# Kernel optimization log

Hardware: AMD Instinct MI355X
Metric: run time of the kernel (lower is better)

The kernel has to match this reference:

```python
"""Two-layer hybrid decoder trunk with parallel head groups (Hymba-style).

Each layer runs one pre-RMSNorm mixer sub-layer. A single combined input
projection feeds two head groups that read the same normalised input:
  * GLA group  : 4 heads of gated linear attention (key dim 64, value dim 128),
                 low-rank data-dependent forget gate, chunked causal form.
  * RWKV group : 8 heads of RWKV-7 time mixing (head size 64) with data-dependent
                 decay and the generalised delta-rule vector-valued state update.
Each group's output is multiplied by a SiLU gate path of its width (taken from
the same input projection). The gated outputs are concatenated (512 + 512 =
1024 mixing width) and sent through one output projection, then a plain
residual add. A final RMSNorm closes the trunk.

Inputs:  x (BATCH, SEQ, D_MODEL) float32 plus per-layer parameters stacked on a
         leading DEPTH axis.
Output:  (BATCH, SEQ, D_MODEL).
"""
import jax, jax.numpy as jnp
from jax import lax
import numpy as np

D_MODEL = 1024
BATCH = 2
SEQ = 8192
DEPTH = 2

D_MIX = D_MODEL
NORM_EPS = 1e-6

GLA_HEADS = 4
GLA_DK = 64
GLA_DV = 128
GLA_KW = GLA_HEADS * GLA_DK
GLA_VW = GLA_HEADS * GLA_DV
GLA_GATE_RANK = 16
GLA_TAU = 16.0
GLA_CHUNK = 64

RWKV_HEAD = 64
RWKV_W = D_MIX - GLA_VW
RWKV_HEADS = RWKV_W // RWKV_HEAD
RWKV_DECAY_RANK = 64
RWKV_A_RANK = 64
RWKV_GN_EPS = 64e-5

GLA_SPLITS = (GLA_KW, GLA_KW, GLA_VW, GLA_GATE_RANK, GLA_VW)
RWKV_SHIFT_SPLITS = (RWKV_W, RWKV_W, RWKV_W, RWKV_DECAY_RANK, RWKV_A_RANK)
GLA_IN = sum(GLA_SPLITS)
RWKV_SHIFT_W = sum(RWKV_SHIFT_SPLITS)
RWKV_IN = RWKV_SHIFT_W + RWKV_W
IN_WIDTH = GLA_IN + RWKV_IN


def _split(t, sizes):
    idx = np.cumsum(np.array(sizes))[:-1].tolist()
    return jnp.split(t, idx, axis=-1)


def _rmsnorm(x, w):
    xf = x.astype(jnp.float32)
    y = xf * lax.rsqrt(jnp.mean(xf * xf, axis=-1, keepdims=True) + NORM_EPS)
    return (y * w.astype(jnp.float32)).astype(x.dtype)


def _gla_chunked(q, k, v, log_a):
    """Causal gated linear attention, chunked form.
    q, k, log_a: (B, T, H, DK) float32; v: (B, T, H, DV). Returns (B, T, H, DV).
    S_t = diag(a_t) S_{t-1} + k_t^T v_t ;  o_t = q_t S_t."""
    B, T, H, DK = q.shape
    DV = v.shape[-1]
    C = GLA_CHUNK
    N = T // C

    def to_chunks(t):
        return t.reshape(B, N, C, H, t.shape[-1]).transpose(1, 0, 3, 2, 4)

    qc, kc, vc, gc = to_chunks(q), to_chunks(k), to_chunks(v), to_chunks(log_a)
    b = jnp.cumsum(gc, axis=3)
    b_last = b[:, :, :, -1:, :]
    q_in = qc * jnp.exp(b)
    k_in = kc * jnp.exp(-b)
    k_st = kc * jnp.exp(b_last - b)
    causal = jnp.tril(jnp.ones((C, C), dtype=bool))
    scores = jnp.einsum('nbhid,nbhjd->nbhij', q_in, k_in)
    scores = jnp.where(causal, scores, 0.0)
    o_intra = jnp.einsum('nbhij,nbhjv->nbhiv', scores, vc)
    d_state = jnp.einsum('nbhjd,nbhjv->nbhdv', k_st, vc)
    chunk_decay = jnp.exp(b_last[:, :, :, 0, :])

    def step(S, inp):
        dS, dec = inp
        return S * dec[..., None] + dS, S

    S0 = jnp.zeros((B, H, DK, DV), jnp.float32)
    _, S_prev = lax.scan(step, S0, (d_state, chunk_decay))
    o_inter = jnp.einsum('nbhid,nbhdv->nbhiv', q_in, S_prev)
    o = o_intra + o_inter
    return o.transpose(1, 0, 3, 2, 4).reshape(B, T, H, DV)


def _rwkv7_scan(r, decay, k, v, kk, a):
    """RWKV-7 generalised delta rule. All inputs (B, T, H, N) float32.
    S_t = S_{t-1} (diag(w_t) - kk_t^T (a_t * kk_t)) + v_t^T k_t ;  y_t = S_t r_t.
    S is (value dim, key dim)."""
    B, T, H, N = r.shape

    def step(S, inp):
        r_t, w_t, k_t, v_t, kk_t, a_t = inp
        sa = jnp.einsum('bhvk,bhk->bhv', S, -kk_t)
        S = (S * w_t[:, :, None, :]
             + sa[..., None] * (kk_t * a_t)[:, :, None, :]
             + v_t[..., None] * k_t[:, :, None, :])
        y = jnp.einsum('bhvk,bhk->bhv', S, r_t)
        return S, y

    xs = tuple(t.transpose(1, 0, 2, 3) for t in (r, decay, k, v, kk, a))
    S0 = jnp.zeros((B, H, N, N), jnp.float32)
    _, y = lax.scan(step, S0, xs)
    return y.transpose(1, 0, 2, 3)


def _hybrid_layer(x, norm_w, w_in, gla_gate_up, gla_gate_bias, gla_norm_w,
                  rwkv_mu, rwkv_w0, rwkv_w_up, rwkv_a0, rwkv_a_up, rwkv_k_k,
                  rwkv_k_a, rwkv_r_k, rwkv_ln_w, rwkv_ln_b, w_out):
    B, T, _ = x.shape
    f32 = jnp.float32
    h = _rmsnorm(x, norm_w)
    u = (h @ w_in).astype(f32)
    gla_u, rwkv_u = u[..., :GLA_IN], u[..., GLA_IN:]

    gq, gk, gv, glr, gg = _split(gla_u, GLA_SPLITS)
    log_a = jax.nn.log_sigmoid(glr @ gla_gate_up.astype(f32) + gla_gate_bias.astype(f32)) / GLA_TAU
    q = gq.reshape(B, T, GLA_HEADS, GLA_DK) * (GLA_DK ** -0.5)
    k = gk.reshape(B, T, GLA_HEADS, GLA_DK)
    v = gv.reshape(B, T, GLA_HEADS, GLA_DV)
    o = _gla_chunked(q, k, v, log_a.reshape(B, T, GLA_HEADS, GLA_DK))
    o = o * lax.rsqrt(jnp.mean(o * o, axis=-1, keepdims=True) + NORM_EPS) * gla_norm_w.astype(f32)
    gla_out = o.reshape(B, T, GLA_VW) * jax.nn.silu(gg)

    shifted_cols = rwkv_u[..., :RWKV_SHIFT_W]
    rg = rwkv_u[..., RWKV_SHIFT_W:]
    prev = jnp.pad(shifted_cols, ((0, 0), (1, 0), (0, 0)))[:, :-1]
    mixed = shifted_cols + (prev - shifted_cols) * rwkv_mu.astype(f32)
    r, rk, rv, wl, al = _split(mixed, RWKV_SHIFT_SPLITS)
    w = -jax.nn.softplus(-(rwkv_w0.astype(f32) + jnp.tanh(wl) @ rwkv_w_up.astype(f32))) - 0.5
    decay = jnp.exp(-jnp.exp(w))
    a = jax.nn.sigmoid(rwkv_a0.astype(f32) + al @ rwkv_a_up.astype(f32))
    kk = (rk * rwkv_k_k.astype(f32)).reshape(B, T, RWKV_HEADS, RWKV_HEAD)
    kk = kk / jnp.maximum(jnp.linalg.norm(kk, axis=-1, keepdims=True), 1e-12)
    rk = rk * (1.0 + (a - 1.0) * rwkv_k_a.astype(f32))
    hs = (B, T, RWKV_HEADS, RWKV_HEAD)
    r_h, k_h, v_h = r.reshape(hs), rk.reshape(hs), rv.reshape(hs)
    y = _rwkv7_scan(r_h, decay.reshape(hs), k_h, v_h, kk, a.reshape(hs))
    mu = jnp.mean(y, axis=-1, keepdims=True)
    var = jnp.mean(jnp.square(y - mu), axis=-1, keepdims=True)
    y = ((y - mu) * lax.rsqrt(var + RWKV_GN_EPS)).reshape(B, T, RWKV_W)
    y = y * rwkv_ln_w.astype(f32) + rwkv_ln_b.astype(f32)
    bonus = jnp.sum(r_h * k_h * rwkv_r_k.astype(f32), axis=-1, keepdims=True) * v_h
    rwkv_out = (y + bonus.reshape(B, T, RWKV_W)) * jax.nn.silu(rg)

    merged = jnp.concatenate([gla_out, rwkv_out], axis=-1).astype(x.dtype)
    return x + merged @ w_out


def setup_inputs(seed: int = 0) -> dict:
    key = jax.random.key(seed)
    ks = jax.random.split(key, 20)
    n = jax.random.normal
    L = DEPTH
    return {
        "x": n(ks[0], (BATCH, SEQ, D_MODEL), jnp.float32),
        "norm_w": 1.0 + 0.05 * n(ks[1], (L, D_MODEL), jnp.float32),
        "w_in": n(ks[2], (L, D_MODEL, IN_WIDTH), jnp.float32) * D_MODEL ** -0.5,
        "gla_gate_up": n(ks[3], (L, GLA_GATE_RANK, GLA_KW), jnp.float32) * GLA_GATE_RANK ** -0.5,
        "gla_gate_bias": 0.1 * n(ks[4], (L, GLA_KW), jnp.float32),
        "gla_norm_w": 1.0 + 0.05 * n(ks[5], (L, GLA_DV), jnp.float32),
        "rwkv_mu": jax.random.uniform(ks[6], (L, RWKV_SHIFT_W), jnp.float32),
        "rwkv_w0": jax.random.uniform(ks[7], (L, RWKV_W), jnp.float32, -6.0, -1.0),
        "rwkv_w_up": 0.1 * n(ks[8], (L, RWKV_DECAY_RANK, RWKV_W), jnp.float32),
        "rwkv_a0": 0.1 * n(ks[9], (L, RWKV_W), jnp.float32),
        "rwkv_a_up": 0.1 * n(ks[10], (L, RWKV_A_RANK, RWKV_W), jnp.float32),
        "rwkv_k_k": 0.85 + 0.05 * n(ks[11], (L, RWKV_W), jnp.float32),
        "rwkv_k_a": 1.0 + 0.05 * n(ks[12], (L, RWKV_W), jnp.float32),
        "rwkv_r_k": 0.1 * n(ks[13], (L, RWKV_HEADS, RWKV_HEAD), jnp.float32),
        "rwkv_ln_w": 1.0 + 0.05 * n(ks[14], (L, RWKV_W), jnp.float32),
        "rwkv_ln_b": 0.02 * n(ks[15], (L, RWKV_W), jnp.float32),
        "w_out": n(ks[16], (L, D_MIX, D_MODEL), jnp.float32) * D_MIX ** -0.5,
        "final_norm_w": 1.0 + 0.05 * n(ks[17], (D_MODEL,), jnp.float32),
    }


def reference(x, norm_w, w_in, gla_gate_up, gla_gate_bias, gla_norm_w, rwkv_mu,
              rwkv_w0, rwkv_w_up, rwkv_a0, rwkv_a_up, rwkv_k_k, rwkv_k_a,
              rwkv_r_k, rwkv_ln_w, rwkv_ln_b, w_out, final_norm_w):
    for l in range(DEPTH):
        x = _hybrid_layer(x, norm_w[l], w_in[l], gla_gate_up[l], gla_gate_bias[l],
                          gla_norm_w[l], rwkv_mu[l], rwkv_w0[l], rwkv_w_up[l],
                          rwkv_a0[l], rwkv_a_up[l], rwkv_k_k[l], rwkv_k_a[l],
                          rwkv_r_k[l], rwkv_ln_w[l], rwkv_ln_b[l], w_out[l])
    return _rmsnorm(x, final_norm_w)
```

## Files before the change

kernel.hip:

```cpp
#include <hip/hip_runtime.h>
#include <hip/hip_cooperative_groups.h>
#include <cstdio>
#include <cstdint>
namespace cg = cooperative_groups;
namespace pg8 {
#define PG8_LAS __attribute__((address_space(3)))
typedef unsigned short bf16_t;
typedef short bf16x8 __attribute__((ext_vector_type(8)));
typedef float f32x4 __attribute__((ext_vector_type(4)));
typedef unsigned u32x4 __attribute__((ext_vector_type(4)));
constexpr int BM = 256, BK = 64, HALF = 128, HTB = HALF * BK * 2  , STAGE_BYTES = 8 * HTB, NXCD = 8, WGM = 8;

__host__ __device__ __forceinline__ int lds_byte(int r, int c) { const int st = (r >> 4) * 2 + (c >> 5), rr = r & 15, cc = c & 31, ob = rr * 64 + cc * 2; return st * 1024 + (ob ^ (((ob >> 9) & 1) << 5)); }
__host__ __device__ __forceinline__ void stage_rc(int b, int& R, int& C) { const int st = b / 1024, sb = b % 1024, swz = sb ^ (((sb >> 9) & 1) << 5); R = (st >> 1) * 16 + swz / 64; C = (st & 1) * 32 + (swz % 64) / 2; }
__host__ __device__ __forceinline__ int perm32(int rho) { const int n = rho >> 4, i = rho & 15; return 8 * (i >> 2) + 4 * n + (i & 3); }

struct Unit { int pm, pn; };
struct Gemm { const bf16_t* A; const bf16_t* Bt; int M, N, K; };

struct StaticOrder {
    int nM, nN, nwg, G, c;
    __host__ __device__ void init(int M, int N, int G_, int c_) { nM = M / BM; nN = N / BM; nwg = nM * nN; G = G_; c = c_; }
    __host__ __device__ bool next(int i, Unit& u) const {
        const long L = (long)i * G + c; if (L >= nwg) return false;
// ... 304 lines not shown
    for (int it = first; it < ntiles; it += stride) {
        const int kb = it / nblk, nb = it % nblk;
        scr[kr * 65 + 4 * nq] = v0.x; scr[kr * 65 + 4 * nq + 1] = v0.y; scr[kr * 65 + 4 * nq + 2] = v0.z; scr[kr * 65 + 4 * nq + 3] = v0.w;
        scr[(32 + kr) * 65 + 4 * nq] = v1.x; scr[(32 + kr) * 65 + 4 * nq + 1] = v1.y; scr[(32 + kr) * 65 + 4 * nq + 2] = v1.z; scr[(32 + kr) * 65 + 4 * nq + 3] = v1.w;
        const int nx = it + stride; v0 = (f32x4){0.f, 0.f, 0.f, 0.f}; v1 = v0;
        if (nx < ntiles) { const int kb2 = nx / nblk, nb2 = nx % nblk, n = 64 * nb2 + 4 * nq; if (n < N) { v0 = *(const f32x4*)(W + (size_t)(64 * kb2 + kr) * N + n); v1 = *(const f32x4*)(W + (size_t)(64 * kb2 + 32 + kr) * N + n); } }
        LBAR();
        { const int n = tid >> 3, kc = tid & 7; const float* sp = scr + (8 * kc) * 65 + n; float o[8];
#pragma unroll
          for (int j = 0; j < 8; ++j) o[j] = sp[j * 65];
          *(v4u*)(WT + (size_t)(64 * nb + n) * K + 64 * kb + 8 * kc) = pack8(o); }
        LBAR();
    }
}
__device__ __forceinline__ void rms_row(const float* xrow, const float* w, bf16* obf, float* of32, int lane) {
    const f32x4* xr = (const f32x4*)xrow + lane; const f32x4* wr = (const f32x4*)w + lane;
    f32x4 v[4]; float s = 0.f;
#pragma unroll
    for (int j = 0; j < 4; ++j) { v[j] = xr[64 * j]; s += (v[j].x * v[j].x + v[j].y * v[j].y) + (v[j].z * v[j].z + v[j].w * v[j].w); }
    const float rs = rsqrtf(wave_sum(s) * (1.f / D) + 1e-6f);
#pragma unroll
    for (int j = 0; j < 4; ++j) { const f32x4 ww = wr[64 * j]; f32x4 o = v[j] * rs * ww;
        if (of32) ((f32x4*)of32 + lane)[64 * j] = o;
        else ((unsigned long long*)obf + lane)[64 * j] = (unsigned long long)pk2(o.x, o.y) | ((unsigned long long)pk2(o.z, o.w) << 32); }
}

constexpr int PITCH = 72, FP = 68, TP = 20;
constexpr int OFF_TW = 0, OFF_AL = 9216, OFF_ARK = 18432, OFF_XA = 27648, OFF_XW = 45056, OFF_AT = 63488, OFF_RT = 72704, OFF_BH = 81920, OFF_KH = 91136,
              OFF_BBT = 100352, OFF_KBT = 109568, OFF_VT = 118784, OFF_TII = 128000, OFF_TOT = 133120, OFF_BC = 135168;
constexpr int OFF_AAK = OFF_TW, OFF_ARB = OFF_AL, OFF_AAB = OFF_XA, OFF_XT = OFF_XW;
constexpr size_t WS_MC = 112 * MiB, WS_NC = 120 * MiB, WS_PP = 136 * MiB, WS_Y0 = 144 * MiB, WS_S0 = 160 * MiB, WS_DEC = 168 * MiB, WS_BON2 = 169 * MiB, WS_UPT = 170 * MiB;
constexpr int NUNIT = 1024;

__device__ __forceinline__ f32x4 mma2(const bf16* Arow, const bf16* Brow, f32x4 acc) {
    acc = __builtin_amdgcn_mfma_f32_16x16x32_bf16(*(const bf16x8*)(Arow), *(const bf16x8*)(Brow), acc, 0, 0, 0);
    acc = __builtin_amdgcn_mfma_f32_16x16x32_bf16(*(const bf16x8*)(Arow + 32), *(const bf16x8*)(Brow + 32), acc, 0, 0, 0);
    return acc;
}

__device__ __forceinline__ void r1_phase(CArgs& a, int l, unsigned char* L, int tid0) {
    asm volatile("" : "+v"(tid0));
    const int wave = __builtin_amdgcn_readfirstlane(tid0 >> 6);
    const bf16* U = (const bf16*)(a.ws + WS_U);
    bf16* TW = (bf16*)(L + OFF_TW); bf16* ALm = (bf16*)(L + OFF_AL); bf16* ARK = (bf16*)(L + OFF_ARK); bf16* AAK = (bf16*)(L + OFF_AAK); bf16* ARB = (bf16*)(L + OFF_ARB);
    float* XA = (float*)(L + OFF_XA); float* XW = (float*)(L + OFF_XW); float* AAB = (float*)(L + OFF_AAB); bf16* XT = (bf16*)(L + OFF_XT);
    bf16* AT = (bf16*)(L + OFF_AT); bf16* RT = (bf16*)(L + OFF_RT); bf16* BH = (bf16*)(L + OFF_BH); bf16* KH = (bf16*)(L + OFF_KH);
    bf16* BBT = (bf16*)(L + OFF_BBT); bf16* KBT = (bf16*)(L + OFF_KBT); bf16* VT = (bf16*)(L + OFF_VT);
    float* TII = (float*)(L + OFF_TII); float* TOT = (float*)(L + OFF_TOT); float* BC = (float*)(L + OFF_BC);
    const bf16* UPT = (const bf16*)(a.ws + WS_UPT) + (size_t)l * 2 * 512 * 64;
    const float* mu = a.in[6] + l * 1664;
    float* WTS = (float*)(L + 135424);
    int hl = -1;
    v4u Pc0, Pc1, Pp0, Pp1, Lrc, Lkc, Lvc, Lrp, Lkp, Lvp; bf16x8 wfa0, wfa1;
#define R1_ISSUE(u_) do { const int lr_ = 64 * ((u_) >> 3) + (tid >> 3); const bf16* ub_ = U + (size_t)lr_ * NPAD; const bf16* up_ = ub_ + C_WL + 16 * (tid & 7); const bf16* uq_ = ub_ + 64 * ((u_) & 7) + 8 * (tid & 7); \
        Pc0 = *(const v4u*)up_; Pc1 = *(const v4u*)(up_ + 8); Lrc = *(const v4u*)(uq_ + C_R); Lkc = *(const v4u*)(uq_ + C_K); Lvc = *(const v4u*)(uq_ + C_V); \
        Pp0 = (v4u){0u, 0u, 0u, 0u}; Pp1 = Pp0; Lrp = Pp0; Lkp = Pp0; Lvp = Pp0; \
        if (lr_ > 0) { Pp0 = *(const v4u*)(up_ - NPAD); Pp1 = *(const v4u*)(up_ - NPAD + 8); Lrp = *(const v4u*)(uq_ + C_R - NPAD); Lkp = *(const v4u*)(uq_ + C_K - NPAD); Lvp = *(const v4u*)(uq_ + C_V - NPAD); } } while (0)
#pragma unroll 1
    for (int unit = blockIdx.x; unit < NUNIT; unit += gridDim.x) {
        int tid = tid0; asm volatile("" : "+v"(tid));
        const int lane = tid & 63, g = lane >> 4, c16 = lane & 15;
        const int ch = unit >> 3, h = unit & 7;
        if (h != hl) { hl = h; LBAR();
            if (tid < 64) { const int c = l * 512 + 64 * h + tid; WTS[tid] = a.in[7][c]; WTS[64 + tid] = a.in[9][c]; WTS[128 + tid] = a.in[11][c]; WTS[192 + tid] = a.in[12][c]; WTS[256 + tid] = a.in[13][c];
                WTS[320 + tid] = mu[64 * h + tid]; WTS[384 + tid] = mu[512 + 64 * h + tid]; WTS[448 + tid] = mu[1024 + 64 * h + tid]; }
            else if (tid < 192) WTS[512 + tid - 64] = mu[1536 + tid - 64];
// ... 35 lines not shown
                lw[i] = -0.60653065971f * sigm(xw); av[i] = sigm(xa);
                r[i] = rc[i] + (rp[i] - rc[i]) * WTS[320 + d0 + i]; const float k = kc[i] + (kp[i] - kc[i]) * WTS[384 + d0 + i]; v[i] = vc[i] + (vp[i] - vc[i]) * WTS[448 + d0 + i];
                kk[i] = k * kkp[i]; nn += kk[i] * kk[i];
                kq[i] = k * (1.f + (av[i] - 1.f) * kap[i]); bon += r[i] * kq[i] * rkp[i];
            }
            nn += __shfl_xor(nn, 1); nn += __shfl_xor(nn, 2); nn += __shfl_xor(nn, 4);
            bon += __shfl_xor(bon, 1); bon += __shfl_xor(bon, 2); bon += __shfl_xor(bon, 4);
            const float inv = __builtin_amdgcn_rsqf(fmaxf(nn, 1e-24f));
#pragma unroll
            for (int i = 0; i < 8; ++i) { const float kn = kk[i] * inv; al[i] = -kn; be[i] = av[i] * kn; XW[t * FP + d0 + i] = lw[i]; }
            if (dg == 0) ((float*)(a.ws + WS_BON2))[lr * 8 + h] = bon;
        }
        LBAR();
        {
            const int d = tid & 63, tb = tid >> 6; float p[8]; float run = 0.f;
#pragma unroll
            for (int i = 0; i < 8; ++i) { run += XW[(8 * tb + i) * FP + d]; p[i] = run; }
            TOT[tb * 64 + d] = run;
            LBAR();
            float off = 0.f;
#pragma unroll
            for (int j = 0; j < 8; ++j) off += (j < tb) ? TOT[j * 64 + d] : 0.f;
#pragma unroll
            for (int i = 0; i < 8; ++i) XW[(8 * tb + i) * FP + d] = off + p[i];
            if (tb == 7) BC[d] = off + run;
        }
        LBAR();
        {
            float at[8], rt[8], bh[8], kh[8];
#pragma unroll
            for (int i = 0; i < 8; ++i) { const float b = XW[t * FP + d0 + i], bc = BC[d0 + i];
                const float eb = __expf(b), enb = __expf(-b), ebp = __expf(b - lw[i]), ebc = __expf(bc - b);
                at[i] = al[i] * ebp; rt[i] = r[i] * eb; bh[i] = be[i] * enb; kh[i] = kq[i] * enb;
                BBT[(d0 + i) * PITCH + t] = (bf16)f2bf(be[i] * ebc); KBT[(d0 + i) * PITCH + t] = (bf16)f2bf(kq[i] * ebc); VT[(d0 + i) * PITCH + t] = (bf16)f2bf(v[i]); }
            *(v4u*)(AT + t * PITCH + d0) = pack8(at); *(v4u*)(RT + t * PITCH + d0) = pack8(rt); *(v4u*)(BH + t * PITCH + d0) = pack8(bh); *(v4u*)(KH + t * PITCH + d0) = pack8(kh);
        }
        asm volatile("" ::: "memory");
        if (unit + (int)gridDim.x < NUNIT) R1_ISSUE(unit + (int)gridDim.x);
        LBAR();
        {
            const int q = wave >> 1, mh = wave & 1;
            const bf16* As = (q < 2) ? AT : RT; const bf16* Bs = (q & 1) ? KH : BH;
#pragma unroll
            for (int t2 = 0; t2 < 2; ++t2) { const int tt = 2 * mh + t2; const int tcol = 16 * tt + c16;
#pragma unroll
                for (int jt = 0; jt < 4; ++jt) {
                    f32x4 acc = {0.f, 0.f, 0.f, 0.f};
                    if (jt <= tt) { acc = mma2(Bs + (16 * jt + c16) * PITCH + 8 * g, As + tcol * PITCH + 8 * g, acc);
#pragma unroll
                        for (int j = 0; j < 4; ++j) { const int jj = 16 * jt + 4 * g + j; const bool keep = (q < 2) ? (jj < tcol) : (jj <= tcol); if (!keep) acc[j] = 0.f; } }
                    if (q == 0) *(f32x4*)(AAB + tcol * FP + 16 * jt + 4 * g) = acc;
                    else { bf16* dst = (q == 1 ? AAK : (q == 2 ? ARB : ARK)); *(v2u*)(dst + tcol * PITCH + 16 * jt + 4 * g) = pack4(acc); }
                } }
        }
        LBAR();
        f32x4 Z[4];
        {
            if (wave == 0) { const int i = g; float Tc[16];
#pragma unroll
                for (int tr = 0; tr < 16; ++tr) { float s0 = (c16 == tr) ? 1.f : 0.f, s1 = 0.f, s2 = 0.f, s3 = 0.f; const float* ar = AAB + (16 * i + tr) * FP + 16 * i;
#pragma unroll
                    for (int j = 0; j < 16; j += 4) { if (j < tr) s0 += ar[j] * Tc[j]; if (j + 1 < tr) s1 += ar[j + 1] * Tc[j + 1]; if (j + 2 < tr) s2 += ar[j + 2] * Tc[j + 2]; if (j + 3 < tr) s3 += ar[j + 3] * Tc[j + 3]; }
                    const float sv = (s0 + s1) + (s2 + s3); Tc[tr] = sv; TII[(i * 16 + tr) * TP + c16] = sv; } }
            if (wave < 4) {
#pragma unroll
                for (int i = 0; i < 4; ++i)
#pragma unroll
                    for (int j = 0; j < 4; ++j) Z[i][j] = bf2f(AT[(16 * i + 4 * g + j) * PITCH + 16 * wave + c16]);
            } else {
#pragma unroll
                for (int i = 0; i < 4; ++i) { f32x4 acc = {0.f, 0.f, 0.f, 0.f}; Z[i] = mma2(AAK + (16 * i + c16) * PITCH + 8 * g, VT + (16 * (wave - 4) + c16) * PITCH + 8 * g, acc); }
            }
        }
        LBAR();
        {
            f32x4 X[4];
#pragma unroll
            for (int i = 0; i < 4; ++i) { f32x4 z = Z[i];
#pragma unroll
                for (int kb = 0; kb < 4; ++kb) if (kb < i) { const f32x4 av = *(const f32x4*)(AAB + (16 * i + c16) * FP + 16 * kb + 4 * g);
#pragma unroll
                    for (int s = 0; s < 4; ++s) z = __builtin_amdgcn_mfma_f32_16x16x4f32(av[s], X[kb][s], z, 0, 0, 0); }
                const f32x4 tv = *(const f32x4*)(TII + (i * 16 + c16) * TP + 4 * g); f32x4 x = {0.f, 0.f, 0.f, 0.f};
#pragma unroll
                for (int s = 0; s < 4; ++s) x = __builtin_amdgcn_mfma_f32_16x16x4f32(tv[s], z[s], x, 0, 0, 0);
                X[i] = x; }
#pragma unroll
            for (int i = 0; i < 4; ++i) *(v2u*)(XT + (16 * wave + c16) * PITCH + 16 * i + 4 * g) = pack4(X[i]);
        }
        LBAR();
        {
            const int q = wave >> 1, hh = wave & 1;
            bf16* MCg = (bf16*)(a.ws + WS_MC) + (size_t)unit * 4096; float* NCg = (float*)(a.ws + WS_NC) + (size_t)unit * 4096;
            bf16* PPg = (bf16*)(a.ws + WS_PP) + (size_t)unit * 4096; bf16* Y0g = (bf16*)(a.ws + WS_Y0) + (size_t)unit * 4096;
#pragma unroll
            for (int t2 = 0; t2 < 2; ++t2) { const int ti = 2 * hh + t2;
#pragma unroll
                for (int tj = 0; tj < 4; ++tj) { f32x4 acc = {0.f, 0.f, 0.f, 0.f}; const int cc = 16 * tj + c16, rr = 16 * ti + 4 * g;
                    if (q == 0) { acc = mma2(XT + (16 * ti + c16) * PITCH + 8 * g, BBT + cc * PITCH + 8 * g, acc); *(v2u*)(MCg + cc * 64 + (ti >> 1) * 32 + g * 8 + (ti & 1) * 4) = pack4(acc); }
                    else if (q == 1) { acc = mma2(BBT + (16 * ti + c16) * PITCH + 8 * g, XT + (64 + cc) * PITCH + 8 * g, acc); acc = mma2(KBT + (16 * ti + c16) * PITCH + 8 * g, VT + cc * PITCH + 8 * g, acc);
                        *(f32x4*)(NCg + cc * 64 + rr) = acc; }
                    else if (q == 2) { acc = mma2(XT + (16 * ti + c16) * PITCH + 8 * g, ARB + cc * PITCH + 8 * g, acc);
                        const v2u rv = *(const v2u*)(RT + cc * PITCH + rr); acc[0] += bf2f(rv.x & 0xffffu); acc[1] += bf2f(rv.x >> 16); acc[2] += bf2f(rv.y & 0xffffu); acc[3] += bf2f(rv.y >> 16);
                        *(v2u*)(PPg + cc * 64 + rr) = pack4(acc); }
                    else { acc = mma2(XT + (64 + 16 * ti + c16) * PITCH + 8 * g, ARB + cc * PITCH + 8 * g, acc); acc = mma2(VT + (16 * ti + c16) * PITCH + 8 * g, ARK + cc * PITCH + 8 * g, acc);
                        *(v2u*)(Y0g + cc * 64 + rr) = pack4(acc); }
                } }
            if (tid < 64) ((float*)(a.ws + WS_DEC))[unit * 64 + tid] = __expf(BC[tid]);
        }
        LBAR();
    }
}

#define LAS3 __attribute__((address_space(3)))
constexpr int R2_SLOT = 12544, R2_NS = 11, R2_FLAGS = R2_SLOT * R2_NS;
__device__ __forceinline__ void r2_scan(CArgs& a, int chain, unsigned char* L, int tid) {
    asm volatile("" : "+v"(tid));
    const int lane = tid & 63, wave = __builtin_amdgcn_readfirstlane(tid >> 6);
    const int h = chain >> 2, e0 = 16 * (chain & 3), g = lane >> 4, c16 = lane & 15;
    volatile LAS3 unsigned* flg = (volatile LAS3 unsigned*)(LAS3 unsigned char*)(L + R2_FLAGS);
    if (tid < 32) flg[tid] = 0u;
    if (tid >= 64 && tid < 64 + R2_NS) *(volatile LAS3 unsigned*)(LAS3 unsigned char*)(L + (tid - 64) * R2_SLOT + 12288 + 252) = 0xffffffffu;
    __syncthreads();
    const bf16* MC = (const bf16*)(a.ws + WS_MC); const float* NC = (const float*)(a.ws + WS_NC); const float* DEC = (const float*)(a.ws + WS_DEC);
    if (wave != 0) {
        int mco[8], nco[4];
#pragma unroll
        for (int q = 0; q < 8; ++q) { const int pos = 64 * q + lane, row = pos >> 3, kc = (pos & 7) ^ (row & 7); mco[q] = row * 64 + kc * 8; }
#pragma unroll
        for (int q = 0; q < 4; ++q) { const int pos = 64 * q + lane, e = pos >> 4, dc = (pos & 15) ^ e; nco[q] = (e0 + e) * 64 + dc * 4; }
#pragma unroll 1
        for (int c = wave - 1; c < 128; c += 7) {
            while ((int)flg[16] < c - (R2_NS - 1)) __builtin_amdgcn_s_sleep(1);
            LAS3 unsigned char* slot = (LAS3 unsigned char*)(L + (c % R2_NS) * R2_SLOT);
            const size_t unit = (size_t)c * 8 + h;
#pragma unroll
            for (int q = 0; q < 8; ++q) __builtin_amdgcn_global_load_lds((const unsigned*)(MC + unit * 4096 + mco[q]), (LAS3 unsigned*)(slot + q * 1024), 16, 0, 0);
#pragma unroll
            for (int q = 0; q < 4; ++q) __builtin_amdgcn_global_load_lds((const unsigned*)(NC + unit * 4096 + nco[q]), (LAS3 unsigned*)(slot + 8192 + q * 1024), 16, 0, 0);
            __builtin_amdgcn_global_load_lds((const unsigned*)(DEC + unit * 64 + lane), (LAS3 unsigned*)(slot + 12288), 4, 0, 0);
        }
        asm volatile("s_waitcnt vmcnt(0)" ::: "memory");
    } else {
        bf16* S0 = (bf16*)(a.ws + WS_S0);
        f32x4 S[4];
#pragma unroll
        for (int m = 0; m < 4; ++m) S[m] = (f32x4){0.f, 0.f, 0.f, 0.f};
        int avail = 0;
#define R2_MARK(c_) (*(volatile LAS3 unsigned*)(LAS3 unsigned char*)(L + ((c_) % R2_NS) * R2_SLOT + 12288 + 252))
#define R2_WAIT(c_) do { while (avail <= (c_)) { const unsigned f0_ = R2_MARK(c_), f1_ = R2_MARK((c_) + 1), f2_ = R2_MARK((c_) + 2); \
            if (f0_ != 0xffffffffu) { avail = (c_) + 1; if (f1_ != 0xffffffffu) { avail = (c_) + 2; if (f2_ != 0xffffffffu) avail = (c_) + 3; } } \
            else __builtin_amdgcn_s_sleep(0); } asm volatile("" ::: "memory"); } while (0)
#define R2_FREE(c_) do { if (lane == 0) { R2_MARK(c_) = 0xffffffffu; flg[16] = (unsigned)((c_) + 1); } } while (0)
#define R2_READ(c_, A_, N_, D_) do { const LAS3 unsigned char* slot_ = (const LAS3 unsigned char*)(L + ((c_) % R2_NS) * R2_SLOT); \
            _Pragma("unroll") for (int mt = 0; mt < 4; ++mt) { const int row = 16 * mt + c16; \
                A_[mt][0] = *(const LAS3 v4u*)(slot_ + (row * 8 + (g ^ (row & 7))) * 16); A_[mt][1] = *(const LAS3 v4u*)(slot_ + (row * 8 + ((4 + g) ^ (row & 7))) * 16); \
                N_[mt] = *(const LAS3 f32x4*)(slot_ + 8192 + (c16 * 16 + ((4 * mt + g) ^ c16)) * 16); \
                D_[mt] = *(const LAS3 f32x4*)(slot_ + 12288 + (16 * mt + 4 * g) * 4); } } while (0)
#define R2_STEP(c_, A_, N_, D_) do { const size_t ub_ = ((size_t)(c_) * 8 + h) * 4096; v2u sb_[4]; \
            _Pragma("unroll") for (int m = 0; m < 4; ++m) { sb_[m] = pack4(S[m]); *(v2u*)(S0 + ub_ + (e0 + c16) * 64 + 16 * m + 4 * g) = sb_[m]; } \
            const v4u b0_ = {sb_[0].x, sb_[0].y, sb_[1].x, sb_[1].y}, b1_ = {sb_[2].x, sb_[2].y, sb_[3].x, sb_[3].y}; \
            const bf16x8 B0_ = __builtin_bit_cast(bf16x8, b0_), B1_ = __builtin_bit_cast(bf16x8, b1_); \
            f32x4 acc_[4]; \
            _Pragma("unroll") for (int mt = 0; mt < 4; ++mt) acc_[mt] = __builtin_amdgcn_mfma_f32_16x16x32_bf16(__builtin_bit_cast(bf16x8, A_[mt][0]), B0_, N_[mt] + S[mt] * D_[mt], 0, 0, 0); \
            _Pragma("unroll") for (int mt = 0; mt < 4; ++mt) S[mt] = __builtin_amdgcn_mfma_f32_16x16x32_bf16(__builtin_bit_cast(bf16x8, A_[mt][1]), B1_, acc_[mt], 0, 0, 0); } while (0)
        v4u Aa[4][2], Ab[4][2]; f32x4 Na[4], Nb[4]; f32x4 Da[4], Db[4];
        R2_WAIT(0); R2_READ(0, Aa, Na, Da);
        asm volatile("s_waitcnt lgkmcnt(0)" ::: "memory");
#pragma unroll 1
        for (int c = 0; c < 128; c += 2) {
            R2_FREE(c);
            R2_WAIT(c + 1); R2_READ(c + 1, Ab, Nb, Db);
            R2_STEP(c, Aa, Na, Da);
            asm volatile("s_waitcnt lgkmcnt(0)" ::: "memory");
            R2_FREE(c + 1);
            if (c + 2 < 128) { R2_WAIT(c + 2); R2_READ(c + 2, Aa, Na, Da); }
            R2_STEP(c + 1, Ab, Nb, Db);
            asm volatile("s_waitcnt lgkmcnt(0)" ::: "memory");
        }
#undef R2_WAIT
#undef R2_MARK
#undef R2_FREE
#undef R2_STEP
#undef R2_READ
    }
    __syncthreads();
}

__device__ __forceinline__ void r3_phase(CArgs& a, int l, int hb, int gw, int NGW, int lane) {
    asm volatile("" : "+v"(lane));
    const int g = lane >> 4, c16 = lane & 15;
    const bf16* U = (const bf16*)(a.ws + WS_U); const bf16* PP = (const bf16*)(a.ws + WS_PP); const bf16* S0 = (const bf16*)(a.ws + WS_S0); const bf16* Y0 = (const bf16*)(a.ws + WS_Y0);
    const float* BON = (const float*)(a.ws + WS_BON2); bf16* MG = (bf16*)(a.ws + WS_XN) + (size_t)hb * MH * D;
    const float* mu_v = a.in[6] + l * 1664 + 1024; const float* lnw = a.in[14] + l * 512; const float* lnb = a.in[15] + l * 512;
    const int erow = 16 * (c16 >> 2) + (c16 & 3);
#pragma unroll 1
    for (int task = gw; task < NUNIT * 4; task += NGW) {
        const int unit = task >> 2, mt = task & 3, ch = unit >> 3, h = unit & 7; const size_t ub = (size_t)unit * 4096;
        const int lr = 64 * ch + 16 * mt + c16; const bf16* urow = U + (size_t)lr * NPAD + 64 * h + 16 * g;
        float vc[16], vp[16], rgf[16];
        unpack8(*(const v4u*)(urow + C_V), vc); unpack8(*(const v4u*)(urow + C_V + 8), vc + 8); unpack8(*(const v4u*)(urow + C_RG), rgf); unpack8(*(const v4u*)(urow + C_RG + 8), rgf + 8);
        if (lr > 0) { unpack8(*(const v4u*)(urow + C_V - NPAD), vp); unpack8(*(const v4u*)(urow + C_V + 8 - NPAD), vp + 8); }
        else {
#pragma unroll
            for (int i = 0; i < 16; ++i) vp[i] = 0.f; }
        const float bon = BON[lr * 8 + h];
        const bf16* pr = PP + ub + (16 * mt + c16) * 64 + 8 * g;
        const bf16x8 B0 = *(const bf16x8*)pr, B1 = *(const bf16x8*)(pr + 32);
        f32x4 Y[4]; bf16x8 SA[4][2];
#pragma unroll
        for (int et = 0; et < 4; ++et) { const bf16* sr = S0 + ub + (erow + 4 * et) * 64 + 8 * g; SA[et][0] = *(const bf16x8*)sr; SA[et][1] = *(const bf16x8*)(sr + 32); }
        const bf16* y0p = Y0 + ub + (16 * mt + c16) * 64 + 16 * g; const v4u y0a = *(const v4u*)y0p, y0b = *(const v4u*)(y0p + 8);
        asm volatile("" ::: "memory");
        { float yf[16]; unpack8(y0a, yf); unpack8(y0b, yf + 8);
#pragma unroll
          for (int et = 0; et < 4; ++et) Y[et] = (f32x4){yf[4 * et], yf[4 * et + 1], yf[4 * et + 2], yf[4 * et + 3]}; }
// ... 30 lines not shown
    float* GW = (float*)(L + OFF_GBC + 256);
    int hl = -1;
    v4u Gl0, Gl1, Gq, Gk, Gv0, Gv1;
#define G1_ISSUE(u_) do { const int lr_ = 64 * ((u_) >> 2) + (tid >> 3), h_ = (u_) & 3, dg_ = tid & 7; const bf16* ur_ = U + (size_t)lr_ * NPAD; \
        Gl0 = *(const v4u*)(ur_ + C_GLR); Gl1 = *(const v4u*)(ur_ + C_GLR + 8); Gq = *(const v4u*)(ur_ + C_GQ + 64 * h_ + 8 * dg_); Gk = *(const v4u*)(ur_ + C_GK + 64 * h_ + 8 * dg_); \
        Gv0 = *(const v4u*)(ur_ + C_GV + 128 * h_ + 16 * dg_); Gv1 = *(const v4u*)(ur_ + C_GV + 128 * h_ + 16 * dg_ + 8); } while (0)
#pragma unroll 1
    for (int unit = blockIdx.x; unit < NGUNIT; unit += gridDim.x) {
        int tid = tid0; asm volatile("" : "+v"(tid));
        const int lane = tid & 63, g = lane >> 4, c16 = lane & 15;
        const int ch = unit >> 2, h = unit & 3;
        if (h != hl) { hl = h; LBAR();
            for (int i = tid; i < 16 * 64; i += NTHR) GW[i] = a.in[3][l * 16 * 256 + (i >> 6) * 256 + 64 * h + (i & 63)];
            if (tid < 64) GW[1024 + tid] = a.in[4][l * 256 + 64 * h + tid];
            LBAR(); }
        const int t = tid >> 3, dg = tid & 7, d0 = 8 * dg, lr = 64 * ch + t, hc = 64 * h + d0;
        if (unit == (int)blockIdx.x) G1_ISSUE(unit);
        float q[8], k[8];
        {
            float glr[16]; unpack8(Gl0, glr); unpack8(Gl1, glr + 8);
            float x[8]; const float* gb = GW + 1024 + d0; const float* gu = GW + d0;
#pragma unroll
            for (int i = 0; i < 8; ++i) x[i] = gb[i];
#pragma unroll
            for (int r = 0; r < 16; ++r) { const f32x4 u0 = *(const f32x4*)(gu + r * 64), u1 = *(const f32x4*)(gu + r * 64 + 4);
                x[0] += glr[r] * u0.x; x[1] += glr[r] * u0.y; x[2] += glr[r] * u0.z; x[3] += glr[r] * u0.w; x[4] += glr[r] * u1.x; x[5] += glr[r] * u1.y; x[6] += glr[r] * u1.z; x[7] += glr[r] * u1.w; }
#pragma unroll
            for (int i = 0; i < 8; ++i) XW[t * FP + d0 + i] = (fminf(x[i], 0.f) - __logf(1.f + __expf(-fabsf(x[i])))) * (1.f / 16.f);
            unpack8(Gq, q); unpack8(Gk, k);
            float vv[16]; const int e0 = 16 * dg; unpack8(Gv0, vv); unpack8(Gv1, vv + 8);
            asm volatile("" ::: "memory");
            if (unit + (int)gridDim.x < NGUNIT) G1_ISSUE(unit + (int)gridDim.x);
#pragma unroll
            for (int i = 0; i < 16; ++i) VT[(e0 + i) * PITCH + t] = (bf16)f2bf(vv[i]);
        }
        LBAR();
        {
            const int d = tid & 63, tb = tid >> 6; float p[8]; float run = 0.f;
#pragma unroll
            for (int i = 0; i < 8; ++i) { run += XW[(8 * tb + i) * FP + d]; p[i] = run; }
            TOT[tb * 64 + d] = run;
            LBAR();
            float off = 0.f;
#pragma unroll
            for (int j = 0; j < 8; ++j) off += (j < tb) ? TOT[j * 64 + d] : 0.f;
#pragma unroll
            for (int i = 0; i < 8; ++i) XW[(8 * tb + i) * FP + d] = off + p[i];
            if (tb == 7) BC[d] = off + run;
        }
        LBAR();
        {
            float qi[8], ki[8];
#pragma unroll
            for (int i = 0; i < 8; ++i) { const float b = XW[t * FP + d0 + i], bc = BC[d0 + i];
                qi[i] = q[i] * 0.125f * __expf(b); ki[i] = k[i] * __expf(-b); KST[(d0 + i) * PITCH + t] = (bf16)f2bf(k[i] * __expf(bc - b)); }
            const v4u qp = pack8(qi);
            *(v4u*)(QI + t * PITCH + d0) = qp; *(v4u*)(KI + t * PITCH + d0) = pack8(ki);
            *(v4u*)((bf16*)(a.ws + WS_QI) + (size_t)unit * 4096 + t * 64 + d0) = qp;
        }
        LBAR();
        {
            const int tt = wave >> 1; const int tcol = 16 * tt + c16;
#pragma unroll
            for (int j2 = 0; j2 < 2; ++j2) { const int jt = 2 * (wave & 1) + j2; f32x4 acc = {0.f, 0.f, 0.f, 0.f};
                if (jt <= tt) { acc = mma2(KI + (16 * jt + c16) * PITCH + 8 * g, QI + tcol * PITCH + 8 * g, acc);
#pragma unroll
                    for (int j = 0; j < 4; ++j) if (16 * jt + 4 * g + j > tcol) acc[j] = 0.f; }
                *(v2u*)(SC + tcol * PITCH + 16 * jt + 4 * g) = pack4(acc); }
            bf16* DSg = (bf16*)(a.ws + WS_DS) + (size_t)unit * 8192;
#pragma unroll
            for (int i = 0; i < 4; ++i) { const int tile = wave * 4 + i, dt = tile & 3, et = tile >> 2; f32x4 acc = {0.f, 0.f, 0.f, 0.f};
                acc = mma2(KST + (16 * dt + c16) * PITCH + 8 * g, VT + (16 * et + c16) * PITCH + 8 * g, acc);
                *(v2u*)(DSg + (16 * et + c16) * 64 + 16 * dt + 4 * g) = pack4(acc); }
            if (tid < 64) ((float*)(a.ws + WS_GDEC))[unit * 64 + tid] = __expf(BC[tid]);
        }
        LBAR();
        {
            bf16* OIg = (bf16*)(a.ws + WS_OI) + (size_t)unit * 8192;
#pragma unroll
            for (int i = 0; i < 4; ++i) { const int tile = wave * 4 + i, tt = tile & 3, et = tile >> 2; f32x4 acc = {0.f, 0.f, 0.f, 0.f};
                acc = mma2(VT + (16 * et + c16) * PITCH + 8 * g, SC + (16 * tt + c16) * PITCH + 8 * g, acc);
                *(v2u*)(OIg + (16 * tt + c16) * 128 + 16 * et + 4 * g) = pack4(acc); }
        }
        LBAR();
    }
}

__device__ __forceinline__ void g2_scan(CArgs& a, int gid) {
    asm volatile("" : "+v"(gid));
    const int h = gid >> 13, ed = gid & 8191, d = gid & 63;
    const bf16* DS = (const bf16*)(a.ws + WS_DS); const float* GD = (const float*)(a.ws + WS_GDEC); bf16* SP = (bf16*)(a.ws + WS_SP);
    float S = 0.f;
#pragma unroll 1
    for (int cb = 0; cb < 128; cb += 16) {
        float ds[16], dc[16];
#pragma unroll
        for (int i = 0; i < 16; ++i) { const size_t unit = (size_t)(cb + i) * 4 + h; ds[i] = bf2f(DS[unit * 8192 + ed]); dc[i] = GD[unit * 64 + d]; }
#pragma unroll
        for (int i = 0; i < 16; ++i) { const size_t unit = (size_t)(cb + i) * 4 + h; SP[unit * 8192 + ed] = (bf16)f2bf(S); S = S * dc[i] + ds[i]; }
    }
}

__device__ __forceinline__ void g3_phase(CArgs& a, int l, int hb, int gw, int NGW, int lane) {
    asm volatile("" : "+v"(lane));
    const int g = lane >> 4, c16 = lane & 15;
    const bf16* U = (const bf16*)(a.ws + WS_U); const bf16* QI = (const bf16*)(a.ws + WS_QI); const bf16* SP = (const bf16*)(a.ws + WS_SP); const bf16* OI = (const bf16*)(a.ws + WS_OI);
    bf16* MG = (bf16*)(a.ws + WS_XN) + (size_t)hb * MH * D; const float* gnw = a.in[5] + l * 128;
    const int erow = 32 * (c16 >> 2) + (c16 & 3);
#pragma unroll 1
    for (int task = gw; task < NGUNIT * 4; task += NGW) {
        const int unit = task >> 2, mt = task & 3, ch = unit >> 2, h = unit & 3;
        const int lr = 64 * ch + 16 * mt + c16; const bf16* urow = U + (size_t)lr * NPAD + C_GG + 128 * h + 32 * g;
        const v4u gg0 = *(const v4u*)urow, gg1 = *(const v4u*)(urow + 8), gg2 = *(const v4u*)(urow + 16), gg3 = *(const v4u*)(urow + 24);
        const bf16* qr = QI + (size_t)unit * 4096 + (16 * mt + c16) * 64 + 8 * g;
// ... 170 lines not shown
```

Before: 1.070 ms.

## Swizzle transposed LDS tiles and restructure RWKV state scan ring loop

Transposed bf16 LDS tiles (BBT, KBT, VT, KST) are now written with an XOR swizzle on 8-element column groups keyed by row, and the MFMA operand loads use a matching swizzled helper. This targets bank conflicts on the column-strided scalar stores into these tiles. The RWKV chunk-state scan drops the ring from 11 to 10 slots and unrolls the loop by slot count so slot indices and LDS offsets are compile-time, with precomputed per-lane offsets and hoisted global store pointers. The change adds code size, and a missed swizzle site would silently corrupt results.

```diff
diff --git a/kernel.hip b/kernel.hip
--- a/kernel.hip
+++ b/kernel.hip
@@ -360,6 +360,13 @@
 constexpr size_t WS_MC = 112 * MiB, WS_NC = 120 * MiB, WS_PP = 136 * MiB, WS_Y0 = 144 * MiB, WS_S0 = 160 * MiB, WS_DEC = 168 * MiB, WS_BON2 = 169 * MiB, WS_UPT = 170 * MiB;
 constexpr int NUNIT = 1024;
 
+__device__ __forceinline__ f32x4 mma2s(const bf16* Ab, int ak, const bf16* Bb, int bk, int g, f32x4 acc) {
+    acc = __builtin_amdgcn_mfma_f32_16x16x32_bf16(*(const bf16x8*)(Ab + ((g ^ ak) << 3)), *(const bf16x8*)(Bb + ((g ^ bk) << 3)), acc, 0, 0, 0);
+    acc = __builtin_amdgcn_mfma_f32_16x16x32_bf16(*(const bf16x8*)(Ab + (((g + 4) ^ ak) << 3)), *(const bf16x8*)(Bb + (((g + 4) ^ bk) << 3)), acc, 0, 0, 0);
+    return acc;
+}
+#define SWK(row) (((row) >> 3) & 7)
+#define SWC(row, t) ((row) * PITCH + ((((t) >> 3) ^ SWK(row)) << 3) + ((t) & 7))
 __device__ __forceinline__ f32x4 mma2(const bf16* Arow, const bf16* Brow, f32x4 acc) {
     acc = __builtin_amdgcn_mfma_f32_16x16x32_bf16(*(const bf16x8*)(Arow), *(const bf16x8*)(Brow), acc, 0, 0, 0);
     acc = __builtin_amdgcn_mfma_f32_16x16x32_bf16(*(const bf16x8*)(Arow + 32), *(const bf16x8*)(Brow + 32), acc, 0, 0, 0);
@@ -461,7 +468,7 @@
             for (int i = 0; i < 8; ++i) { const float b = XW[t * FP + d0 + i], bc = BC[d0 + i];
                 const float eb = __expf(b), enb = __expf(-b), ebp = __expf(b - lw[i]), ebc = __expf(bc - b);
                 at[i] = al[i] * ebp; rt[i] = r[i] * eb; bh[i] = be[i] * enb; kh[i] = kq[i] * enb;
-                BBT[(d0 + i) * PITCH + t] = (bf16)f2bf(be[i] * ebc); KBT[(d0 + i) * PITCH + t] = (bf16)f2bf(kq[i] * ebc); VT[(d0 + i) * PITCH + t] = (bf16)f2bf(v[i]); }
+                BBT[SWC(d0 + i, t)] = (bf16)f2bf(be[i] * ebc); KBT[SWC(d0 + i, t)] = (bf16)f2bf(kq[i] * ebc); VT[SWC(d0 + i, t)] = (bf16)f2bf(v[i]); }
             *(v4u*)(AT + t * PITCH + d0) = pack8(at); *(v4u*)(RT + t * PITCH + d0) = pack8(rt); *(v4u*)(BH + t * PITCH + d0) = pack8(bh); *(v4u*)(KH + t * PITCH + d0) = pack8(kh);
         }
         asm volatile("" ::: "memory");
@@ -498,7 +505,7 @@
                     for (int j = 0; j < 4; ++j) Z[i][j] = bf2f(AT[(16 * i + 4 * g + j) * PITCH + 16 * wave + c16]);
             } else {
 #pragma unroll
-                for (int i = 0; i < 4; ++i) { f32x4 acc = {0.f, 0.f, 0.f, 0.f}; Z[i] = mma2(AAK + (16 * i + c16) * PITCH + 8 * g, VT + (16 * (wave - 4) + c16) * PITCH + 8 * g, acc); }
+                for (int i = 0; i < 4; ++i) { f32x4 acc = {0.f, 0.f, 0.f, 0.f}; const int er = 16 * (wave - 4) + c16; Z[i] = mma2s(AAK + (16 * i + c16) * PITCH, 0, VT + er * PITCH, SWK(er), g, acc); }
             }
         }
         LBAR();
@@ -526,13 +533,13 @@
             for (int t2 = 0; t2 < 2; ++t2) { const int ti = 2 * hh + t2;
 #pragma unroll
                 for (int tj = 0; tj < 4; ++tj) { f32x4 acc = {0.f, 0.f, 0.f, 0.f}; const int cc = 16 * tj + c16, rr = 16 * ti + 4 * g;
-                    if (q == 0) { acc = mma2(XT + (16 * ti + c16) * PITCH + 8 * g, BBT + cc * PITCH + 8 * g, acc); *(v2u*)(MCg + cc * 64 + (ti >> 1) * 32 + g * 8 + (ti & 1) * 4) = pack4(acc); }
-                    else if (q == 1) { acc = mma2(BBT + (16 * ti + c16) * PITCH + 8 * g, XT + (64 + cc) * PITCH + 8 * g, acc); acc = mma2(KBT + (16 * ti + c16) * PITCH + 8 * g, VT + cc * PITCH + 8 * g, acc);
+                    if (q == 0) { acc = mma2s(XT + (16 * ti + c16) * PITCH, 0, BBT + cc * PITCH, SWK(cc), g, acc); *(v2u*)(MCg + cc * 64 + (ti >> 1) * 32 + g * 8 + (ti & 1) * 4) = pack4(acc); }
+                    else if (q == 1) { const int ar = 16 * ti + c16; acc = mma2s(BBT + ar * PITCH, SWK(ar), XT + (64 + cc) * PITCH, 0, g, acc); acc = mma2s(KBT + ar * PITCH, SWK(ar), VT + cc * PITCH, SWK(cc), g, acc);
                         *(f32x4*)(NCg + cc * 64 + rr) = acc; }
                     else if (q == 2) { acc = mma2(XT + (16 * ti + c16) * PITCH + 8 * g, ARB + cc * PITCH + 8 * g, acc);
                         const v2u rv = *(const v2u*)(RT + cc * PITCH + rr); acc[0] += bf2f(rv.x & 0xffffu); acc[1] += bf2f(rv.x >> 16); acc[2] += bf2f(rv.y & 0xffffu); acc[3] += bf2f(rv.y >> 16);
                         *(v2u*)(PPg + cc * 64 + rr) = pack4(acc); }
-                    else { acc = mma2(XT + (64 + 16 * ti + c16) * PITCH + 8 * g, ARB + cc * PITCH + 8 * g, acc); acc = mma2(VT + (16 * ti + c16) * PITCH + 8 * g, ARK + cc * PITCH + 8 * g, acc);
+                    else { acc = mma2(XT + (64 + 16 * ti + c16) * PITCH + 8 * g, ARB + cc * PITCH + 8 * g, acc); { const int ar = 16 * ti + c16; acc = mma2s(VT + ar * PITCH, SWK(ar), ARK + cc * PITCH, 0, g, acc); }
                         *(v2u*)(Y0g + cc * 64 + rr) = pack4(acc); }
                 } }
             if (tid < 64) ((float*)(a.ws + WS_DEC))[unit * 64 + tid] = __expf(BC[tid]);
@@ -542,7 +549,7 @@
 }
 
 #define LAS3 __attribute__((address_space(3)))
-constexpr int R2_SLOT = 12544, R2_NS = 11, R2_FLAGS = R2_SLOT * R2_NS;
+constexpr int R2_SLOT = 12544, R2_NS = 10, R2_FLAGS = R2_SLOT * R2_NS;
 __device__ __forceinline__ void r2_scan(CArgs& a, int chain, unsigned char* L, int tid) {
     asm volatile("" : "+v"(tid));
     const int lane = tid & 63, wave = __builtin_amdgcn_readfirstlane(tid >> 6);
@@ -571,46 +578,51 @@
         }
         asm volatile("s_waitcnt vmcnt(0)" ::: "memory");
     } else {
-        bf16* S0 = (bf16*)(a.ws + WS_S0);
+        bf16* S0 = (bf16*)(a.ws + WS_S0) + (size_t)h * 4096 + (e0 + c16) * 64 + 4 * g;
         f32x4 S[4];
 #pragma unroll
         for (int m = 0; m < 4; ++m) S[m] = (f32x4){0.f, 0.f, 0.f, 0.f};
         int avail = 0;
-#define R2_MARK(c_) (*(volatile LAS3 unsigned*)(LAS3 unsigned char*)(L + ((c_) % R2_NS) * R2_SLOT + 12288 + 252))
-#define R2_WAIT(c_) do { while (avail <= (c_)) { const unsigned f0_ = R2_MARK(c_), f1_ = R2_MARK((c_) + 1), f2_ = R2_MARK((c_) + 2); \
+        const LAS3 unsigned char* Lb = (const LAS3 unsigned char*)L;
+        const int offA0 = (c16 * 8 + (g ^ (c16 & 7))) * 16, offA1 = (c16 * 8 + ((4 + g) ^ (c16 & 7))) * 16;
+        int offN[4];
+#pragma unroll
+        for (int mt = 0; mt < 4; ++mt) offN[mt] = 8192 + (c16 * 16 + ((4 * mt + g) ^ c16)) * 16;
+        const int offD = 12288 + 16 * g;
+#define R2_MARKS(s_) (*(volatile LAS3 unsigned*)(LAS3 unsigned char*)(L + (s_) * R2_SLOT + 12288 + 252))
+#define R2_WAITS(c_, s_) do { while (avail <= (c_)) { const unsigned f0_ = R2_MARKS(s_), f1_ = R2_MARKS(((s_) + 1) % R2_NS), f2_ = R2_MARKS(((s_) + 2) % R2_NS); \
             if (f0_ != 0xffffffffu) { avail = (c_) + 1; if (f1_ != 0xffffffffu) { avail = (c_) + 2; if (f2_ != 0xffffffffu) avail = (c_) + 3; } } \
             else __builtin_amdgcn_s_sleep(0); } asm volatile("" ::: "memory"); } while (0)
-#define R2_FREE(c_) do { if (lane == 0) { R2_MARK(c_) = 0xffffffffu; flg[16] = (unsigned)((c_) + 1); } } while (0)
-#define R2_READ(c_, A_, N_, D_) do { const LAS3 unsigned char* slot_ = (const LAS3 unsigned char*)(L + ((c_) % R2_NS) * R2_SLOT); \
-            _Pragma("unroll") for (int mt = 0; mt < 4; ++mt) { const int row = 16 * mt + c16; \
-                A_[mt][0] = *(const LAS3 v4u*)(slot_ + (row * 8 + (g ^ (row & 7))) * 16); A_[mt][1] = *(const LAS3 v4u*)(slot_ + (row * 8 + ((4 + g) ^ (row & 7))) * 16); \
-                N_[mt] = *(const LAS3 f32x4*)(slot_ + 8192 + (c16 * 16 + ((4 * mt + g) ^ c16)) * 16); \
-                D_[mt] = *(const LAS3 f32x4*)(slot_ + 12288 + (16 * mt + 4 * g) * 4); } } while (0)
-#define R2_STEP(c_, A_, N_, D_) do { const size_t ub_ = ((size_t)(c_) * 8 + h) * 4096; v2u sb_[4]; \
-            _Pragma("unroll") for (int m = 0; m < 4; ++m) { sb_[m] = pack4(S[m]); *(v2u*)(S0 + ub_ + (e0 + c16) * 64 + 16 * m + 4 * g) = sb_[m]; } \
-            const v4u b0_ = {sb_[0].x, sb_[0].y, sb_[1].x, sb_[1].y}, b1_ = {sb_[2].x, sb_[2].y, sb_[3].x, sb_[3].y}; \
-            const bf16x8 B0_ = __builtin_bit_cast(bf16x8, b0_), B1_ = __builtin_bit_cast(bf16x8, b1_); \
-            f32x4 acc_[4]; \
-            _Pragma("unroll") for (int mt = 0; mt < 4; ++mt) acc_[mt] = __builtin_amdgcn_mfma_f32_16x16x32_bf16(__builtin_bit_cast(bf16x8, A_[mt][0]), B0_, N_[mt] + S[mt] * D_[mt], 0, 0, 0); \
-            _Pragma("unroll") for (int mt = 0; mt < 4; ++mt) S[mt] = __builtin_amdgcn_mfma_f32_16x16x32_bf16(__builtin_bit_cast(bf16x8, A_[mt][1]), B1_, acc_[mt], 0, 0, 0); } while (0)
-        v4u Aa[4][2], Ab[4][2]; f32x4 Na[4], Nb[4]; f32x4 Da[4], Db[4];
-        R2_WAIT(0); R2_READ(0, Aa, Na, Da);
+        v4u A[2][4][2]; f32x4 Nn[2][4], Dd[2][4];
+#define R2_READS(s_, p_) do { _Pragma("unroll") for (int mt = 0; mt < 4; ++mt) { \
+                A[p_][mt][0] = *(const LAS3 v4u*)(Lb + (s_) * R2_SLOT + mt * 2048 + offA0); A[p_][mt][1] = *(const LAS3 v4u*)(Lb + (s_) * R2_SLOT + mt * 2048 + offA1); \
+                Nn[p_][mt] = *(const LAS3 f32x4*)(Lb + (s_) * R2_SLOT + offN[mt]); Dd[p_][mt] = *(const LAS3 f32x4*)(Lb + (s_) * R2_SLOT + mt * 64 + offD); } } while (0)
+        R2_WAITS(0, 0); R2_READS(0, 0);
         asm volatile("s_waitcnt lgkmcnt(0)" ::: "memory");
 #pragma unroll 1
-        for (int c = 0; c < 128; c += 2) {
-            R2_FREE(c);
-            R2_WAIT(c + 1); R2_READ(c + 1, Ab, Nb, Db);
-            R2_STEP(c, Aa, Na, Da);
-            asm volatile("s_waitcnt lgkmcnt(0)" ::: "memory");
-            R2_FREE(c + 1);
-            if (c + 2 < 128) { R2_WAIT(c + 2); R2_READ(c + 2, Aa, Na, Da); }
-            R2_STEP(c + 1, Ab, Nb, Db);
-            asm volatile("s_waitcnt lgkmcnt(0)" ::: "memory");
-        }
-#undef R2_WAIT
-#undef R2_MARK
-#undef R2_FREE
-#undef R2_STEP
+        for (int c0 = 0; c0 < 128; c0 += R2_NS) {
+#pragma unroll
+            for (int k = 0; k < R2_NS; ++k) { const int c = c0 + k;
+                if (c < 128) {
+                    R2_MARKS(k) = 0xffffffffu; flg[16] = (unsigned)(c + 1);
+                    if (c + 1 < 128) { R2_WAITS(c + 1, (k + 1) % R2_NS); R2_READS((k + 1) % R2_NS, (k + 1) & 1); }
+                    bf16* sp = S0 + (size_t)c * (8 * 4096); v2u sb[4];
+#pragma unroll
+                    for (int m = 0; m < 4; ++m) { sb[m] = pack4(S[m]); *(v2u*)(sp + 16 * m) = sb[m]; }
+                    const v4u b0 = {sb[0].x, sb[0].y, sb[1].x, sb[1].y}, b1 = {sb[2].x, sb[2].y, sb[3].x, sb[3].y};
+                    const bf16x8 B0 = __builtin_bit_cast(bf16x8, b0), B1 = __builtin_bit_cast(bf16x8, b1);
+                    f32x4 acc[4];
+#pragma unroll
+                    for (int mt = 0; mt < 4; ++mt) acc[mt] = __builtin_amdgcn_mfma_f32_16x16x32_bf16(__builtin_bit_cast(bf16x8, A[k & 1][mt][0]), B0, Nn[k & 1][mt] + S[mt] * Dd[k & 1][mt], 0, 0, 0);
+#pragma unroll
+                    for (int mt = 0; mt < 4; ++mt) S[mt] = __builtin_amdgcn_mfma_f32_16x16x32_bf16(__builtin_bit_cast(bf16x8, A[k & 1][mt][1]), B1, acc[mt], 0, 0, 0);
+                    asm volatile("s_waitcnt lgkmcnt(0)" ::: "memory");
+                } }
+        }
+#undef R2_WAITS
+#undef R2_MARKS
+#undef R2_READS
+#define R2_READ 0
 #undef R2_READ
     }
     __syncthreads();
@@ -707,7 +719,7 @@
             asm volatile("" ::: "memory");
             if (unit + (int)gridDim.x < NGUNIT) G1_ISSUE(unit + (int)gridDim.x);
 #pragma unroll
-            for (int i = 0; i < 16; ++i) VT[(e0 + i) * PITCH + t] = (bf16)f2bf(vv[i]);
+            for (int i = 0; i < 16; ++i) VT[SWC(e0 + i, t)] = (bf16)f2bf(vv[i]);
         }
         LBAR();
         {
@@ -728,7 +740,7 @@
             float qi[8], ki[8];
 #pragma unroll
             for (int i = 0; i < 8; ++i) { const float b = XW[t * FP + d0 + i], bc = BC[d0 + i];
-                qi[i] = q[i] * 0.125f * __expf(b); ki[i] = k[i] * __expf(-b); KST[(d0 + i) * PITCH + t] = (bf16)f2bf(k[i] * __expf(bc - b)); }
+                qi[i] = q[i] * 0.125f * __expf(b); ki[i] = k[i] * __expf(-b); KST[SWC(d0 + i, t)] = (bf16)f2bf(k[i] * __expf(bc - b)); }
             const v4u qp = pack8(qi);
             *(v4u*)(QI + t * PITCH + d0) = qp; *(v4u*)(KI + t * PITCH + d0) = pack8(ki);
             *(v4u*)((bf16*)(a.ws + WS_QI) + (size_t)unit * 4096 + t * 64 + d0) = qp;
@@ -745,7 +757,7 @@
             bf16* DSg = (bf16*)(a.ws + WS_DS) + (size_t)unit * 8192;
 #pragma unroll
             for (int i = 0; i < 4; ++i) { const int tile = wave * 4 + i, dt = tile & 3, et = tile >> 2; f32x4 acc = {0.f, 0.f, 0.f, 0.f};
-                acc = mma2(KST + (16 * dt + c16) * PITCH + 8 * g, VT + (16 * et + c16) * PITCH + 8 * g, acc);
+                { const int ar = 16 * dt + c16, br = 16 * et + c16; acc = mma2s(KST + ar * PITCH, SWK(ar), VT + br * PITCH, SWK(br), g, acc); }
                 *(v2u*)(DSg + (16 * et + c16) * 64 + 16 * dt + 4 * g) = pack4(acc); }
             if (tid < 64) ((float*)(a.ws + WS_GDEC))[unit * 64 + tid] = __expf(BC[tid]);
         }
@@ -754,7 +766,7 @@
             bf16* OIg = (bf16*)(a.ws + WS_OI) + (size_t)unit * 8192;
 #pragma unroll
             for (int i = 0; i < 4; ++i) { const int tile = wave * 4 + i, tt = tile & 3, et = tile >> 2; f32x4 acc = {0.f, 0.f, 0.f, 0.f};
-                acc = mma2(VT + (16 * et + c16) * PITCH + 8 * g, SC + (16 * tt + c16) * PITCH + 8 * g, acc);
+                { const int ar = 16 * et + c16; acc = mma2s(VT + ar * PITCH, SWK(ar), SC + (16 * tt + c16) * PITCH, 0, g, acc); }
                 *(v2u*)(OIg + (16 * tt + c16) * 128 + 16 * et + 4 * g) = pack4(acc); }
         }
         LBAR();
```

Result: faster. 1.003 ms (-6.2%).
